# Kernel tuning notes

Hardware: AMD Instinct MI355X
Metric: run time of the kernel (lower is better)

## Reference

```python
"""Two-layer bidirectional hybrid encoder trunk with parallel head groups.

Each layer is a pre-RMSNorm residual block modulated by a per-sequence conditioning
vector c (adaLN shift / scale / gate). One combined input projection feeds three
parallel token mixers that all read the same modulated input:
  A) LongNet-style dilated sliding-window attention with ALiBi; three (window, dilation)
     branches (128,1), (512,4), (2048,16) merged by their softmax denominators,
  B) PoolFormer-style multi-scale centred mean pooling (windows 2,4,8,16) minus identity,
     per-group linear map and per-channel scale,
  C) NATTEN-style 2-D neighbourhood attention over a (ROWS x 64) token grid with a learned
     2-D relative position bias.
Mixer outputs are concatenated over head groups and sent through one output projection,
then a conditioned SwiGLU FFN follows. A final RMSNorm closes the trunk.

Inputs: x (BATCH, SEQ, D_MODEL), c (BATCH, D_MODEL), per-layer stacked weights.
Output: (BATCH, SEQ, D_MODEL).
"""
import jax, jax.numpy as jnp
from jax import lax
import numpy as np

D_MODEL = 1024
BATCH = 8
SEQ = 4096
DEPTH = 2

HEAD_DIM = 64
N_HEADS_A = 6
N_HEADS_C = 6
WIDTH_A = N_HEADS_A * HEAD_DIM
WIDTH_C = N_HEADS_C * HEAD_DIM
WIDTH_B = D_MODEL - WIDTH_A - WIDTH_C
POOL_WINDOWS = (2, 4, 8, 16)
N_POOL_GROUPS = len(POOL_WINDOWS)
POOL_GROUP_DIM = WIDTH_B // N_POOL_GROUPS
DILATED_CONFIGS = ((128, 1), (512, 4), (2048, 16))
GRID_W = 64
NA_ROWS_MAX = 8
NA_COLS = 16
D_FF = -(-(8 * D_MODEL) // (3 * 256)) * 256
PROJ_WIDTH = 3 * WIDTH_A + WIDTH_B + 3 * WIDTH_C
EPS = 1e-6
NEG = -1e30


def rmsnorm(x, g):
    xf = x.astype(jnp.float32)
    y = xf * lax.rsqrt(jnp.mean(xf * xf, axis=-1, keepdims=True) + EPS)
    return (y * g.astype(jnp.float32)).astype(x.dtype)


def to_heads(a, n_heads):
    b, s, _ = a.shape
    return a.reshape(b, s, n_heads, HEAD_DIM).transpose(0, 2, 1, 3)


def from_heads(a):
    b, h, s, d = a.shape
    return a.transpose(0, 2, 1, 3).reshape(b, s, h * d)


def dilated_window_branch(q, k, v, slopes, window, dil):
    """Bidirectional dilated window: query t attends to t + j*dil, |j| <= window/(2*dil).
    Positions are regrouped by t mod dil so the pattern becomes a banded window of
    +-half positions inside each residue subsequence, evaluated on 3-block bands.
    Returns normalised output (B,H,S,hd) and log-sum-exp (B,H,S), both float32."""
    B, H, S, hd = q.shape
    half = window // (2 * dil)
    blk = half
    chunk = dil * blk
    L = -(-S // chunk) * chunk
    n = L // dil
    nb = n // blk

    def prep(a):
        a = jnp.pad(a, ((0, 0), (0, 0), (0, L - S), (0, 0)))
        a = a.reshape(B, H, n, dil, hd).transpose(0, 1, 3, 2, 4)
        return a.reshape(B, H, dil, nb, blk, hd)

    def band(a):
        z = jnp.zeros_like(a[:, :, :, :1])
        prev = jnp.concatenate([z, a[:, :, :, :-1]], axis=3)
        nxt = jnp.concatenate([a[:, :, :, 1:], z], axis=3)
        return jnp.concatenate([prev, a, nxt], axis=4)

    qb = prep(q)
    kn = band(prep(k))
    vn = band(prep(v))

    qi = jnp.arange(nb)[:, None] * blk + jnp.arange(blk)[None, :]
    ki = (jnp.arange(nb)[:, None] - 1) * blk + jnp.arange(3 * blk)[None, :]
    rel = ki[:, None, :] - qi[:, :, None]
    kpos = ki[None] * dil + jnp.arange(dil)[:, None, None]
    kvalid = (ki >= 0)[None] & (kpos < S)
    allowed = (jnp.abs(rel) <= half)[None] & kvalid[:, :, None, :]
    dist = (jnp.abs(rel) * dil).astype(jnp.float32)

    s = jnp.einsum('bhrnqd,bhrnkd->bhrnqk', qb, kn,
                   preferred_element_type=jnp.float32) * (hd ** -0.5)
    s = s - slopes[None, :, None, None, None, None] * dist[None, None, None]
    s = jnp.where(allowed[None, None], s, NEG)
    m = jnp.max(s, axis=-1, keepdims=True)
    p = jnp.exp(s - m)
    den = jnp.sum(p, axis=-1)
    o = jnp.einsum('bhrnqk,bhrnkd->bhrnqd', p.astype(v.dtype), vn,
                   preferred_element_type=jnp.float32) / den[..., None]
    lse = m[..., 0] + jnp.log(den)
    o = o.reshape(B, H, dil, n, hd).transpose(0, 1, 3, 2, 4).reshape(B, H, L, hd)[:, :, :S]
    lse = lse.reshape(B, H, dil, n).transpose(0, 1, 3, 2).reshape(B, H, L)[:, :, :S]
    return o, lse


def dilated_mixture_attention(q, k, v):
    """LongNet mixture of dilations: branch outputs weighted by their softmax denominators."""
    n_h = q.shape[1]
    slopes = 2.0 ** (-8.0 * (jnp.arange(n_h, dtype=jnp.float32) + 1.0) / n_h)
    outs, lses = [], []
    for window, dil in DILATED_CONFIGS:
        o, lse = dilated_window_branch(q, k, v, slopes, window, dil)
        outs.append(o)
        lses.append(lse)
    w = jax.nn.softmax(jnp.stack(lses, axis=0), axis=0)
    return jnp.sum(w[..., None] * jnp.stack(outs, axis=0), axis=0)


def neighbourhood_attention(q, k, v, rpb):
    """2-D neighbourhood attention on the (ROWS, GRID_W) grid; window min(8,ROWS) x 16,
    clamped inside the grid; key/value rows gathered per query row; rpb (H, 15, 31)."""
    B, H, S, hd = q.shape
    R = S // GRID_W
    wr = min(NA_ROWS_MAX, R)
    q = q.reshape(B, H, R, GRID_W, hd)
    k = k.reshape(B, H, R, GRID_W, hd)
    v = v.reshape(B, H, R, GRID_W, hd)
    rows = jnp.arange(R)
    rstart = jnp.clip(rows - wr // 2, 0, R - wr)
    krow = rstart[:, None] + jnp.arange(wr)[None, :]
    kg = k[:, :, krow]
    vg = v[:, :, krow]
    cols = jnp.arange(GRID_W)
    cstart = jnp.clip(cols - NA_COLS // 2, 0, GRID_W - NA_COLS)
    col_in = (cols[None, :] >= cstart[:, None]) & (cols[None, :] < cstart[:, None] + NA_COLS)
    s = jnp.einsum('bhrqd,bhrikd->bhrqik', q, kg,
                   preferred_element_type=jnp.float32) * (hd ** -0.5)
    dr = krow - rows[:, None] + (NA_ROWS_MAX - 1)
    dc = jnp.clip(cols[None, :] - cols[:, None] + NA_COLS - 1, 0, 2 * NA_COLS - 2)
    bias = rpb[:, dr[:, None, :, None], dc[None, :, None, :]]
    s = s + bias[None].astype(jnp.float32)
    s = jnp.where(col_in[:, None, :], s, NEG)
    p = jax.nn.softmax(s, axis=(-2, -1))
    o = jnp.einsum('bhrqik,bhrikd->bhrqd', p.astype(v.dtype), vg,
                   preferred_element_type=jnp.float32)
    return o.reshape(B, H, S, hd)


def multiscale_pool(u, w_pool, pool_scale):
    """Centred mean pooling (valid positions only) minus identity, per-group linear, per-channel scale.
    u: (B,S,WIDTH_B); w_pool: (G,gd,gd); pool_scale: (WIDTH_B,)."""
    B, S, _ = u.shape
    uf = u.astype(jnp.float32)
    csum = jnp.concatenate([jnp.zeros((B, 1, WIDTH_B), jnp.float32), jnp.cumsum(uf, axis=1)], axis=1)
    t = jnp.arange(S)
    outs = []
    for g, w in enumerate(POOL_WINDOWS):
        lo = jnp.clip(t - w // 2, 0, S - 1)
        hi = jnp.clip(t + w // 2 - 1, 0, S - 1)
        seg = csum[:, :, g * POOL_GROUP_DIM:(g + 1) * POOL_GROUP_DIM]
        tot = seg[:, hi + 1] - seg[:, lo]
        cnt = (hi - lo + 1).astype(jnp.float32)
        outs.append(tot / cnt[None, :, None])
    pooled = jnp.concatenate(outs, axis=-1) - uf
    pooled = pooled.reshape(B, S, N_POOL_GROUPS, POOL_GROUP_DIM)
    y = jnp.einsum('bsgc,gcd->bsgd', pooled, w_pool.astype(jnp.float32)).reshape(B, S, WIDTH_B)
    return y * pool_scale.astype(jnp.float32)


def setup_inputs(seed: int = 0) -> dict:
    key = jax.random.key(seed)
    ks = jax.random.split(key, 16)
    f32 = jnp.float32
    nrm = lambda k, shape, sc: jax.random.normal(k, shape, f32) * sc
    return {
        "x": nrm(ks[0], (BATCH, SEQ, D_MODEL), 1.0),
        "c": nrm(ks[1], (BATCH, D_MODEL), 1.0),
        "w_ada": nrm(ks[2], (DEPTH, D_MODEL, 6 * D_MODEL), D_MODEL ** -0.5),
        "b_ada": nrm(ks[3], (DEPTH, 6 * D_MODEL), 0.02),
        "norm_mix": 1.0 + nrm(ks[4], (DEPTH, D_MODEL), 0.05),
        "w_in": nrm(ks[5], (DEPTH, D_MODEL, PROJ_WIDTH), D_MODEL ** -0.5),
        "norm_a_out": 1.0 + nrm(ks[6], (DEPTH, WIDTH_A), 0.05),
        "norm_c_out": 1.0 + nrm(ks[7], (DEPTH, WIDTH_C), 0.05),
        "w_pool": nrm(ks[8], (DEPTH, N_POOL_GROUPS, POOL_GROUP_DIM, POOL_GROUP_DIM), POOL_GROUP_DIM ** -0.5),
        "pool_scale": 1.0 + nrm(ks[9], (DEPTH, WIDTH_B), 0.1),
        "rpb": nrm(ks[10], (DEPTH, N_HEADS_C, 2 * NA_ROWS_MAX - 1, 2 * NA_COLS - 1), 0.1),
        "w_out": nrm(ks[11], (DEPTH, D_MODEL, D_MODEL), D_MODEL ** -0.5),
        "norm_ffn": 1.0 + nrm(ks[12], (DEPTH, D_MODEL), 0.05),
        "w_ffn_in": nrm(ks[13], (DEPTH, D_MODEL, 2 * D_FF), D_MODEL ** -0.5),
        "w_ffn_out": nrm(ks[14], (DEPTH, D_FF, D_MODEL), D_FF ** -0.5),
        "norm_final": 1.0 + nrm(ks[15], (D_MODEL,), 0.05),
    }


def reference(x, c, w_ada, b_ada, norm_mix, w_in, norm_a_out, norm_c_out, w_pool,
              pool_scale, rpb, w_out, norm_ffn, w_ffn_in, w_ffn_out, norm_final):
    dt = x.dtype
    c_act = jax.nn.silu(c)
    splits = np.cumsum([WIDTH_A, WIDTH_A, WIDTH_A, WIDTH_B, WIDTH_C, WIDTH_C]).tolist()
    for l in range(DEPTH):
        mod = c_act @ w_ada[l] + b_ada[l]
        sh1, sc1, g1, sh2, sc2, g2 = jnp.split(mod, 6, axis=-1)

        h = rmsnorm(x, norm_mix[l]) * (1.0 + sc1[:, None]) + sh1[:, None]
        z = h @ w_in[l]
        qa, ka, va, ub, qc, kc, vc = jnp.split(z, splits, axis=-1)

        oa = dilated_mixture_attention(to_heads(qa, N_HEADS_A), to_heads(ka, N_HEADS_A),
                                       to_heads(va, N_HEADS_A))
        oa = rmsnorm(from_heads(oa), norm_a_out[l]).astype(dt)
        ob = multiscale_pool(ub, w_pool[l], pool_scale[l]).astype(dt)
        oc = neighbourhood_attention(to_heads(qc, N_HEADS_C), to_heads(kc, N_HEADS_C),
                                     to_heads(vc, N_HEADS_C), rpb[l])
        oc = rmsnorm(from_heads(oc), norm_c_out[l]).astype(dt)

        mix = jnp.concatenate([oa, ob, oc], axis=-1) @ w_out[l]
        x = x + g1[:, None] * mix

        h2 = rmsnorm(x, norm_ffn[l]) * (1.0 + sc2[:, None]) + sh2[:, None]
        gate, up = jnp.split(h2 @ w_ffn_in[l], 2, axis=-1)
        ffn = (jax.nn.silu(gate) * up) @ w_ffn_out[l]
        x = x + g2[:, None] * ffn
    return rmsnorm(x, norm_final)
```

## Files before the change

### kernel.hip

```cpp
#include <hip/hip_runtime.h>
#include <hip/hip_cooperative_groups.h>
#include <cstdio>
#include <cstdint>
namespace cg = cooperative_groups;
#ifndef MK_PER_PHASE
#define MK_PER_PHASE 0
#endif
namespace pg8 {
#define PG8_LAS __attribute__((address_space(3)))
typedef unsigned short bf16_t;
typedef short bf16x8 __attribute__((ext_vector_type(8)));
typedef float f32x4 __attribute__((ext_vector_type(4)));
typedef unsigned u32x4 __attribute__((ext_vector_type(4)));
constexpr int BM = 256, BK = 64, HALF = 128, HTB = HALF * BK * 2  , STAGE_BYTES = 8 * HTB, NXCD = 8, WGM = 8;

__host__ __device__ __forceinline__ int lds_byte(int r, int c) { const int st = (r >> 4) * 2 + (c >> 5), rr = r & 15, cc = c & 31, ob = rr * 64 + cc * 2; return st * 1024 + (ob ^ (((ob >> 9) & 1) << 5)); }
__host__ __device__ __forceinline__ void stage_rc(int b, int& R, int& C) { const int st = b / 1024, sb = b % 1024, swz = sb ^ (((sb >> 9) & 1) << 5); R = (st >> 1) * 16 + swz / 64; C = (st & 1) * 32 + (swz % 64) / 2; }
__host__ __device__ __forceinline__ int perm32(int rho) { const int n = rho >> 4, i = rho & 15; return 8 * (i >> 2) + 4 * n + (i & 3); }

struct Unit { int pm, pn; };
struct Gemm { const bf16_t* A; const bf16_t* Bt; int M, N, K; };

struct StaticOrder {
    int nM, nN, nwg, G, c;
// ... 184 lines not shown
            for (int b = 0; b < 2; ++b)
#pragma unroll
                for (int m = 0; m < 4; ++m)
#pragma unroll
                    for (int n = 0; n < 2; ++n) acc[a][b][m][n] = (f32x4){0.f, 0.f, 0.f, 0.f};
        cur = nxt; cA = nA; cB = nB; ++ui;
        if constexpr (ALIGN_EPI) { if (wr == 1) PG8_BAR; }
    }
    PG8_WAIT_V(0);
    if constexpr (!ALIGN_EPI) { if (wr == 0) PG8_BAR; }
    PG8_BAR;
    if constexpr (Epi::AFTER_DRAIN) { E.fused(acc, cur, wr, wc, fr, fq, lds, wid, lane); S.done(cur); }
#undef PG8_SA
#undef PG8_SB
#undef PG8_STAGE
#undef PG8_LDA
#undef PG8_LDB
#undef PG8_MMA
#undef PG8_WAIT_V
#undef PG8_WAIT_L
#undef PG8_BAR
#undef PG8_SCHED
}
}

#define LAS __attribute__((address_space(3)))
typedef unsigned short bf16_t;
typedef short bf16x8 __attribute__((ext_vector_type(8)));
typedef short s16x4 __attribute__((ext_vector_type(4)));
typedef float f32x4 __attribute__((ext_vector_type(4)));
typedef float f32x16 __attribute__((ext_vector_type(16)));
typedef unsigned u32x4 __attribute__((ext_vector_type(4)));
typedef unsigned u32x2 __attribute__((ext_vector_type(2)));

constexpr int NWAVES = 8, NTHR = 512;
constexpr int NB = 8, SEQ = 4096, DM = 1024, MTOK = NB * SEQ, PW = 2560, FF = 2816, NLAYER = 2;
constexpr int LDS_BYTES = 147456;
constexpr float EPS = 1e-6f, LOG2E = 1.4426950408889634f, LN2 = 0.6931471805599453f;
constexpr size_t MiB = 1u << 20;
constexpr size_t WS_MOD = 0;
constexpr size_t WS_BAR = 512 * 1024;
constexpr size_t WS_W = 1 * MiB, W_LAYER = 24 * MiB;
constexpr size_t W_IN = 0, W_OUT = 5 * MiB, W_FI = 7 * MiB, W_FO = 18 * MiB;
constexpr size_t WS_H = 49 * MiB;
constexpr size_t WS_Z = 113 * MiB;
constexpr size_t ZSEG = (size_t)48 * 4096 * 64;
constexpr size_t WS_MIX = 273 * MiB;
constexpr size_t WS_ACT = 113 * MiB;
constexpr size_t WS_OBR = 337 * MiB, OBR_STRIDE = 24 * MiB;
constexpr size_t WS_LSE = 433 * MiB;
constexpr size_t WS_X = 440 * MiB;
constexpr size_t WS_END = 504 * MiB;
static_assert(WS_ACT + (size_t)MTOK * FF * 2 <= WS_OBR && WS_Z + (size_t)MTOK * PW * 2 <= WS_MIX && W_FO + (size_t)DM * FF * 2 <= W_LAYER, "ws map");

__device__ __forceinline__ float wave_sum(float v) {
#pragma unroll
    for (int o = 1; o < 64; o <<= 1) v += __shfl_xor(v, o);
    return v;
}
__device__ __forceinline__ unsigned f2bf(float f) { unsigned u = __builtin_bit_cast(unsigned, f); return (u + 0x7fffu + ((u >> 16) & 1u)) >> 16; }
__device__ __forceinline__ unsigned pk2(float lo, float hi) { return f2bf(lo) | (f2bf(hi) << 16); }
__device__ __forceinline__ float bf_lo(unsigned w) { return __builtin_bit_cast(float, w << 16); }
__device__ __forceinline__ float bf_hi(unsigned w) { return __builtin_bit_cast(float, w & 0xffff0000u); }
#define LDS_WAIT() asm volatile("s_waitcnt lgkmcnt(0)" ::: "memory")

struct Args {
    const float *x, *c, *w_ada, *b_ada, *norm_mix, *w_in, *norm_a_out, *norm_c_out, *w_pool, *pool_scale, *rpb, *w_out, *norm_ffn, *w_ffn_in, *w_ffn_out, *norm_final;
    float* out; unsigned char* ws; int ph_lo, ph_hi;
};

template <bool SWG>
__device__ __forceinline__ void transpose_item(const float* W, int K, int N, bf16_t* WT, LAS float* scr, int item, int lane) {
    const int nblk = N / 32, kb = item / nblk, nb = item % nblk, k0 = 64 * kb, n0 = 32 * nb;
    int d0 = n0;
    if (SWG) { const int bj = n0 / FF, j = n0 % FF; d0 = 256 * (j / 128) + 128 * bj + (j % 128); }
    float tv[32];
#pragma unroll
    for (int i = 0; i < 32; ++i) tv[i] = W[(size_t)(k0 + 2 * i + (lane >> 5)) * N + n0 + (lane & 31)];
#pragma unroll
    for (int i = 0; i < 32; ++i) scr[(2 * i + (lane >> 5)) * 33 + (lane & 31)] = tv[i];
    LDS_WAIT();
    const int c = lane & 7;
#pragma unroll
    for (int j = 0; j < 4; ++j) { const int n = (lane >> 3) + 8 * j; const LAS float* s = scr + (8 * c) * 33 + n;
        u32x4 o; o.x = pk2(s[0 * 33], s[1 * 33]); o.y = pk2(s[2 * 33], s[3 * 33]); o.z = pk2(s[4 * 33], s[5 * 33]); o.w = pk2(s[6 * 33], s[7 * 33]);
        *(u32x4*)(WT + (size_t)(d0 + n) * K + k0 + 8 * c) = o; }
    LDS_WAIT();
}

__device__ __forceinline__ void phase_p0(const Args& a, LAS unsigned char* lds, int tid, int lane, int wave) {
    float* mod = (float*)(a.ws + WS_MOD);
    for (int item = blockIdx.x; item < 192; item += gridDim.x) {
        LAS float* sc = (LAS float*)lds;
        LAS float* red = (LAS float*)(lds + 32768);
        for (int i = tid; i < 8192; i += NTHR) { const float v = a.c[i]; sc[(i & 1023) * 8 + (i >> 10)] = v / (1.0f + __expf(-v)); }
        __syncthreads();
        const int l = item / 96, cb = item % 96, col = cb * 64 + lane;
        const float* wp = a.w_ada + (size_t)l * DM * 6144 + (size_t)(wave * 128) * 6144 + col;
        float acc0 = 0.f, acc1 = 0.f, acc2 = 0.f, acc3 = 0.f, acc4 = 0.f, acc5 = 0.f, acc6 = 0.f, acc7 = 0.f;
#pragma unroll 16
        for (int k = 0; k < 128; ++k) {
            const float w = wp[(size_t)k * 6144];
            const f32x4 s0 = *(const LAS f32x4*)(sc + (wave * 128 + k) * 8), s1 = *(const LAS f32x4*)(sc + (wave * 128 + k) * 8 + 4);
            acc0 += w * s0[0]; acc1 += w * s0[1]; acc2 += w * s0[2]; acc3 += w * s0[3]; acc4 += w * s1[0]; acc5 += w * s1[1]; acc6 += w * s1[2]; acc7 += w * s1[3];
        }
        red[(wave * 8 + 0) * 64 + lane] = acc0; red[(wave * 8 + 1) * 64 + lane] = acc1; red[(wave * 8 + 2) * 64 + lane] = acc2; red[(wave * 8 + 3) * 64 + lane] = acc3;
        red[(wave * 8 + 4) * 64 + lane] = acc4; red[(wave * 8 + 5) * 64 + lane] = acc5; red[(wave * 8 + 6) * 64 + lane] = acc6; red[(wave * 8 + 7) * 64 + lane] = acc7;
        __syncthreads();
        { const int b = wave; float s = 0.f;
#pragma unroll
          for (int w = 0; w < 8; ++w) s += red[(w * 8 + b) * 64 + lane];
          mod[((size_t)l * NB + b) * 6144 + col] = s + a.b_ada[(size_t)l * 6144 + col]; }
        __syncthreads();
    }
    LAS float* scr = (LAS float*)(lds + wave * 16384);
    const int gw = blockIdx.x * NWAVES + wave, NGW = gridDim.x * NWAVES;
    constexpr int I_IN = (DM / 64) * (PW / 32), I_OUT = (DM / 64) * (DM / 32), I_FI = (DM / 64) * (2 * FF / 32), I_FO = (FF / 64) * (DM / 32), I_L = I_IN + I_OUT + I_FI + I_FO;
    for (int it = gw; it < NLAYER * I_L; it += NGW) {
        const int l = it / I_L; int r = it % I_L;
        unsigned char* wl = a.ws + WS_W + (size_t)l * W_LAYER;
        if (r < I_IN) { transpose_item<false>(a.w_in + (size_t)l * DM * PW, DM, PW, (bf16_t*)(wl + W_IN), scr, r, lane); continue; } r -= I_IN;
        if (r < I_OUT) { transpose_item<false>(a.w_out + (size_t)l * DM * DM, DM, DM, (bf16_t*)(wl + W_OUT), scr, r, lane); continue; } r -= I_OUT;
        if (r < I_FI) { transpose_item<true>(a.w_ffn_in + (size_t)l * DM * 2 * FF, DM, 2 * FF, (bf16_t*)(wl + W_FI), scr, r, lane); continue; } r -= I_FI;
        transpose_item<false>(a.w_ffn_out + (size_t)l * FF * DM, FF, DM, (bf16_t*)(wl + W_FO), scr, r, lane);
    }
}

template <bool FINAL>
__device__ __forceinline__ void norm_rows(const float* X, const float* g, const float* sc, const float* sh, bf16_t* H, float* outF, int gw, int NGW, int lane) {
    for (int m = 2 * gw; m < MTOK; m += 2 * NGW) {
        const f32x4* xr = (const f32x4*)(X + (size_t)m * DM) + lane;
        f32x4 v[2][4]; float s0 = 0.f, s1 = 0.f;
#pragma unroll
        for (int j = 0; j < 4; ++j) { v[0][j] = xr[64 * j]; v[1][j] = xr[256 + 64 * j]; }
#pragma unroll
        for (int j = 0; j < 4; ++j) { s0 += (v[0][j][0] * v[0][j][0] + v[0][j][1] * v[0][j][1]) + (v[0][j][2] * v[0][j][2] + v[0][j][3] * v[0][j][3]);
                                      s1 += (v[1][j][0] * v[1][j][0] + v[1][j][1] * v[1][j][1]) + (v[1][j][2] * v[1][j][2] + v[1][j][3] * v[1][j][3]); }
        const float rstd0 = 1.0f / sqrtf(wave_sum(s0) * (1.0f / DM) + EPS), rstd1 = 1.0f / sqrtf(wave_sum(s1) * (1.0f / DM) + EPS);
        const int b = m >> 12;
#pragma unroll
        for (int j = 0; j < 4; ++j) { const int col = 4 * lane + 256 * j; const f32x4 gv = *(const f32x4*)(g + col);
            f32x4 y0 = v[0][j] * rstd0 * gv, y1 = v[1][j] * rstd1 * gv;
            if (FINAL) { *(f32x4*)(outF + (size_t)m * DM + col) = y0; *(f32x4*)(outF + (size_t)(m + 1) * DM + col) = y1; }
            else { const f32x4 scv = *(const f32x4*)(sc + (size_t)b * 6144 + col) + 1.0f, shv = *(const f32x4*)(sh + (size_t)b * 6144 + col);
                y0 = y0 * scv + shv; y1 = y1 * scv + shv; u32x2 w0, w1; w0.x = pk2(y0[0], y0[1]); w0.y = pk2(y0[2], y0[3]); w1.x = pk2(y1[0], y1[1]); w1.y = pk2(y1[2], y1[3]);
                *(u32x2*)(H + (size_t)m * DM + col) = w0; *(u32x2*)(H + (size_t)(m + 1) * DM + col) = w1; } }
    }
}


template <bool FINAL>
__device__ __forceinline__ void norm_rows_bf(const bf16_t* X, const float* g, const float* sc, const float* sh, bf16_t* H, float* outF, int gw, int NGW, int lane) {
    constexpr int NR = 4;
    for (int m = NR * gw; m < MTOK; m += NR * NGW) {
        const u32x4* xr = (const u32x4*)(X + (size_t)m * DM) + lane;
        u32x4 raw[NR][2];
#pragma unroll
        for (int r = 0; r < NR; ++r) { raw[r][0] = xr[128 * r]; raw[r][1] = xr[128 * r + 64]; }
        float ss[NR];
#pragma unroll
        for (int r = 0; r < NR; ++r) { ss[r] = 0.f;
#pragma unroll
            for (int j = 0; j < 2; ++j)
#pragma unroll
                for (int e = 0; e < 4; ++e) { const unsigned w = raw[r][j][e]; const float lo = bf_lo(w), hi = bf_hi(w); ss[r] += lo * lo + hi * hi; } }
        float rstd[NR];
#pragma unroll
        for (int r = 0; r < NR; ++r) rstd[r] = 1.0f / sqrtf(wave_sum(ss[r]) * (1.0f / DM) + EPS);
        const int b = m >> 12;
#pragma unroll
        for (int j = 0; j < 2; ++j) { const int col = 8 * lane + 512 * j;
            float gg[8], aa[8], bb[8];
#pragma unroll
            for (int q = 0; q < 2; ++q) { const f32x4 gv = *(const f32x4*)(g + col + 4 * q);
                f32x4 scv = (f32x4){0.f, 0.f, 0.f, 0.f}, shv = scv;
                if (!FINAL) { scv = *(const f32x4*)(sc + (size_t)b * 6144 + col + 4 * q); shv = *(const f32x4*)(sh + (size_t)b * 6144 + col + 4 * q); }
#pragma unroll
                for (int e = 0; e < 4; ++e) { gg[4 * q + e] = gv[e]; aa[4 * q + e] = 1.0f + scv[e]; bb[4 * q + e] = shv[e]; } }
#pragma unroll
            for (int r = 0; r < NR; ++r) {
                float y[8];
#pragma unroll
                for (int e = 0; e < 4; ++e) { const unsigned w = raw[r][j][e]; y[2 * e] = bf_lo(w) * rstd[r] * gg[2 * e]; y[2 * e + 1] = bf_hi(w) * rstd[r] * gg[2 * e + 1]; }
                if (!FINAL) {
#pragma unroll
                    for (int e = 0; e < 8; ++e) y[e] = y[e] * aa[e] + bb[e]; }
                if (FINAL) { float* o = outF + (size_t)(m + r) * DM + col; *(f32x4*)o = (f32x4){y[0], y[1], y[2], y[3]}; *(f32x4*)(o + 4) = (f32x4){y[4], y[5], y[6], y[7]}; }
                else { u32x4 w; w.x = pk2(y[0], y[1]); w.y = pk2(y[2], y[3]); w.z = pk2(y[4], y[5]); w.w = pk2(y[6], y[7]); *(u32x4*)(H + (size_t)(m + r) * DM + col) = w; } } }
    }
}
__device__ __forceinline__ void pool_phase(const Args& a, int l, LAS unsigned char* lds, int tid) {
    const bf16_t* UB = (const bf16_t*)(a.ws + WS_Z) + 6 * ZSEG; bf16_t* MIX = (bf16_t*)(a.ws + WS_MIX);
    LAS bf16_t* us = (LAS bf16_t*)lds;
    LAS float* pl = (LAS float*)(lds + 40960);
    const int G = gridDim.x; int unit = blockIdx.x;
    if (unit >= 512) return;
    const int gd = tid & 255, g = gd >> 6, d = gd & 63, th = tid >> 8, hw = 1 << g, c = gd;
    float wp[64];
    { const float* wpp = a.w_pool + (size_t)l * 4 * 4096 + (size_t)g * 4096 + d;
#pragma unroll
      for (int cc = 0; cc < 64; ++cc) wp[cc] = wpp[cc * 64]; }
    const float psc = a.pool_scale[l * 256 + gd];
    u32x4 pre[5];
#define POOL_LOAD(unit_) do { const int b_ = (unit_) >> 6, t0_ = ((unit_) & 63) * 64; _Pragma("unroll") for (int i_ = 0; i_ < 5; ++i_) { const int q_ = tid + NTHR * i_, rr_ = q_ >> 5, ch_ = q_ & 31, t_ = t0_ - 8 + rr_; \
        pre[i_] = (u32x4){0u, 0u, 0u, 0u}; if (t_ >= 0 && t_ < SEQ) pre[i_] = *(const u32x4*)(UB + (size_t)(b_ * SEQ + t_) * 256 + ch_ * 8); } } while (0)
    POOL_LOAD(unit);
#define US(row_) __builtin_bit_cast(float, (unsigned)us[(row_) * 256 + c] << 16)
    for (; unit < 512; unit += G) {
        const int b = unit >> 6, t0 = (unit & 63) * 64;
        __syncthreads();
#pragma unroll
        for (int i = 0; i < 5; ++i) { const int q = tid + NTHR * i, rr = q >> 5, ch = q & 31; *(LAS u32x4*)(us + rr * 256 + ch * 8) = pre[i]; }
        __syncthreads();
        if (unit + G < 512) POOL_LOAD(unit + G);
        { const int tt0 = th * 32; float s = 0.f;
          for (int q = tt0 + 8 - hw; q <= tt0 + 8 + hw - 1; ++q) s += US(q);
          for (int tt = tt0; tt < tt0 + 32; tt += 4) {
              float av[4], bv[4], cv[4], ic[4];
#pragma unroll
              for (int e = 0; e < 4; ++e) { av[e] = US(tt + e + 8 + hw); bv[e] = US(tt + e + 8 - hw); cv[e] = US(tt + e + 8);
                  const int t = t0 + tt + e; int lo = t - hw; if (lo < 0) lo = 0; int hi = t + hw - 1; if (hi > SEQ - 1) hi = SEQ - 1; ic[e] = __builtin_amdgcn_rcpf((float)(hi - lo + 1)); }
#pragma unroll
              for (int e = 0; e < 4; ++e) { pl[(tt + e) * 260 + c] = s * ic[e] - cv[e]; s += av[e] - bv[e]; } } }
        __syncthreads();
        for (int tt = th * 32; tt < th * 32 + 32; tt += 2) { const LAS f32x4* pr0 = (const LAS f32x4*)(pl + tt * 260 + g * 64); const LAS f32x4* pr1 = (const LAS f32x4*)(pl + (tt + 1) * 260 + g * 64);
            float acc0 = 0.f, acc1 = 0.f, acc2 = 0.f, acc3 = 0.f;
#pragma unroll
            for (int c4 = 0; c4 < 16; ++c4) { const f32x4 p = pr0[c4], q = pr1[c4];
                acc0 += p[0] * wp[4 * c4] + p[1] * wp[4 * c4 + 1]; acc1 += p[2] * wp[4 * c4 + 2] + p[3] * wp[4 * c4 + 3];
                acc2 += q[0] * wp[4 * c4] + q[1] * wp[4 * c4 + 1]; acc3 += q[2] * wp[4 * c4 + 2] + q[3] * wp[4 * c4 + 3]; }
            MIX[(size_t)(b * SEQ + t0 + tt) * DM + 384 + gd] = (bf16_t)f2bf((acc0 + acc1) * psc);
            MIX[(size_t)(b * SEQ + t0 + tt + 1) * DM + 384 + gd] = (bf16_t)f2bf((acc2 + acc3) * psc); }
    }
#undef US
#undef POOL_LOAD
    __syncthreads();
}

constexpr int VP = 144;
constexpr int KT_OFF = 0, VT_OFF = 384 * VP, RPB_OFF = 2 * 384 * VP;
static_assert(RPB_OFF + 6 * 15 * 31 * 4 <= 131072, "attention LDS map");
struct PassDesc { int mode, b, h, ls, res, i0, r0, sub; };
#define D_KRLO(d_) rstart_of((d_).r0)
#define D_KRHI(d_) (rstart_of((d_).r0 + 3) + 7)
__device__ __forceinline__ int rstart_of(int r) { int s = r - 4; return s < 0 ? 0 : (s > 56 ? 56 : s); }
__device__ __forceinline__ s16x4 vtr(const LAS unsigned char* p) { return __builtin_bit_cast(s16x4, __builtin_amdgcn_ds_read_tr16_b64_v4i16((LAS s16x4*)p)); }
constexpr int NA_UNITS = 48 * 3 * 16, NC_UNITS = 48 * 16;

__device__ __forceinline__ void get_pass(int s, int nA, PassDesc& d) {
    const int x = blockIdx.x & 7, li = blockIdx.x >> 3, G = gridDim.x; const bool xa = (G == 256);
    d.mode = 0; d.b = 0; d.h = 0; d.ls = 0; d.res = 0; d.i0 = 0; d.r0 = 0; d.sub = 0;
    if (s < nA) { const int ia = xa ? li + 32 * s : (int)blockIdx.x + s * G, bh = (xa ? 6 * x : 0) + ia / 48, u = ia % 48, br = u >> 4, q = u & 15; d.mode = 0; d.b = bh / 6; d.h = bh % 6; d.ls = 2 * br;
        const int cpr = 16 >> d.ls;
        d.res = q / cpr; d.i0 = (q % cpr) * 256; }
    else { const int c = s - nA, ic = xa ? li + 32 * (c >> 1) : (int)blockIdx.x + (c >> 1) * G, bh = (xa ? 6 * x : 0) + ic / 16, quad = ic & 15; d.mode = 1; d.b = bh / 6; d.h = bh % 6; d.sub = c & 1; d.r0 = 4 * quad; }
}
__device__ __forceinline__ int pass_qtok(const PassDesc& d, int wave, int lane) {
    const int r = lane & 31;
    return d.mode == 0 ? (((d.i0 + 32 * wave + r) << d.ls) + d.res) : ((d.r0 + 2 * (wave >> 2) + (r >> 4)) * 64 + 16 * (wave & 3) + (r & 15));
}
__device__ __forceinline__ void attn_load_kv(const PassDesc& d, const bf16_t* Z, int tid, u32x4 (&kr)[6], u32x4 (&vr)[6]) {
    const bf16_t* Kb = Z + (size_t)(d.mode == 0 ? 1 : 4) * ZSEG + (size_t)(d.b * 6 + d.h) * SEQ * 64;
    const int n = SEQ >> d.ls;
#pragma unroll
    for (int i = 0; i < 6; ++i) { const int q = tid + NTHR * i, row = q >> 3, ch = q & 7; int tok;
        if (d.mode == 0) { int j = d.i0 - 64 + row; j = j < 0 ? 0 : (j > n - 1 ? n - 1 : j); tok = (j << d.ls) + d.res; }
        else { const int krhi_ = D_KRHI(d); int kr_ = D_KRLO(d) + 6 * d.sub + (row >> 6); kr_ = kr_ > krhi_ ? krhi_ : kr_; tok = kr_ * 64 + (row & 63); }
        const bf16_t* p = Kb + tok * 64 + ch * 8; kr[i] = *(const u32x4*)p; vr[i] = *(const u32x4*)(p + ZSEG); }
}
__device__ __forceinline__ void attn_load_q(const PassDesc& d, const bf16_t* Z, int wave, int lane, bf16x8 (&qf)[4]) {
    const bf16_t* qp = Z + (size_t)(d.mode == 0 ? 0 : 3) * ZSEG + ((size_t)(d.b * 6 + d.h) * SEQ + pass_qtok(d, wave, lane)) * 64 + 8 * (lane >> 5);
#pragma unroll
    for (int s = 0; s < 4; ++s) qf[s] = *(const bf16x8*)(qp + 16 * s);
}
__device__ __forceinline__ void attn_stage(LAS unsigned char* lds, int tid, const u32x4 (&kr)[6], const u32x4 (&vr)[6]) {
#pragma unroll
    for (int i = 0; i < 6; ++i) { const int q = tid + NTHR * i, row = q >> 3, ch = q & 7;
        *(LAS u32x4*)(lds + KT_OFF + row * VP + ch * 16) = kr[i]; *(LAS u32x4*)(lds + VT_OFF + row * VP + ch * 16) = vr[i]; }
}

template <int MODE>
__device__ __forceinline__ void attn_compute(const PassDesc& d, LAS unsigned char* lds, const LAS float* rpbl, const bf16x8 (&qf)[4], float& m, float& l, f32x16& o0, f32x16& o1, int wave, int lane) {
    const int r = lane & 31, hh = lane >> 5;
    const int n = SEQ >> d.ls, qi = d.i0 + 32 * wave + r;
    const float slope2 = exp2f(-8.0f * (float)(d.h + 1) / 6.0f) * LOG2E * (float)(1 << d.ls);
    const int pair = wave >> 2, g = wave & 3, rq = d.r0 + 2 * pair + (r >> 4), cq = 16 * g + (r & 15);
    int cstart = cq - 8; cstart = cstart < 0 ? 0 : (cstart > 48 ? 48 : cstart);
    const int rs = rstart_of(rq), kc0 = (g == 0) ? 0 : (g == 1 ? 8 : (g == 2 ? 24 : 32));
    const int wlo = rstart_of(d.r0 + 2 * pair), whi = rstart_of(d.r0 + 2 * pair + 1) + 7;
    constexpr int NST = (MODE == 0) ? 5 : 6;
    int s_lo = NST, s_hi = 0;
#pragma unroll
    for (int st = 0; st < NST; ++st) { bool act;
        if (MODE == 0) { const int jb_ = d.i0 - 64 + 32 * (wave + st); act = !(jb_ + 31 < 0 || jb_ >= n); }
        else { const int kr_ = D_KRLO(d) + 6 * d.sub + st; act = !(kr_ > D_KRHI(d) || kr_ < wlo || kr_ > whi); }
        if (act) { s_lo = st < s_lo ? st : s_lo; s_hi = st + 1; } }
    if (s_lo >= s_hi) return;
#define ATT_ROWBASE(st_) ((MODE == 0) ? 32 * (wave + (st_)) : 64 * (st_) + kc0)
#define ATT_QK(dst_, st_) do { const LAS unsigned char* kp_ = lds + KT_OFF + (ATT_ROWBASE(st_) + r) * VP + 16 * hh; bf16x8 kf_[4]; \
        _Pragma("unroll") for (int s_ = 0; s_ < 4; ++s_) kf_[s_] = *(const LAS bf16x8*)(kp_ + 32 * s_); \
        _Pragma("unroll") for (int i_ = 0; i_ < 16; ++i_) dst_[i_] = 0.f; \
        _Pragma("unroll") for (int s_ = 0; s_ < 4; ++s_) dst_ = __builtin_amdgcn_mfma_f32_32x32x16_bf16(kf_[s_], qf[s_], dst_, 0, 0, 0); } while (0)
    f32x16 sa; ATT_QK(sa, s_lo);
#pragma unroll 1
    for (int st = s_lo; st < s_hi; ++st) {
        const int rowbase = ATT_ROWBASE(st), jb = d.i0 - 64 + rowbase, krow = D_KRLO(d) + 6 * d.sub + st;
        f32x16 sn = sa;
        if (st + 1 < s_hi) ATT_QK(sn, st + 1);
        float sv[16]; float mloc = -1e30f;
        typedef float f32x2 __attribute__((ext_vector_type(2)));
        if (MODE == 0) {
            const float rel0 = (float)(jb + 4 * hh - qi);
            const float lo = fmaxf(-64.0f, (float)(-qi)), hi = fminf(64.0f, (float)(n - 1 - qi)), mid = 0.5f * (lo + hi), hwid = 0.5f * (hi - lo);
            const f32x2 r2 = (f32x2){rel0, rel0}, m2 = (f32x2){rel0 - mid, rel0 - mid}, ns2 = (f32x2){-slope2, -slope2};
#pragma unroll
            for (int i = 0; i < 16; i += 2) { const f32x2 c2 = (f32x2){(float)((i & 3) + 8 * (i >> 2)), (float)(((i + 1) & 3) + 8 * ((i + 1) >> 2))};
                const f32x2 rel = r2 + c2, rc = m2 + c2; const f32x2 ar = (f32x2){__builtin_fabsf(rel.x), __builtin_fabsf(rel.y)};
                const f32x2 s2 = ar * ns2 + (f32x2){sa[i], sa[i + 1]};
                sv[i] = (__builtin_fabsf(rc.x) <= hwid) ? s2.x : -1e30f; sv[i + 1] = (__builtin_fabsf(rc.y) <= hwid) ? s2.y : -1e30f; }
        } else {
            const LAS float* bp = rpbl + (d.h * 15 + (krow - rq + 7)) * 31 + (kc0 + 4 * hh - cq + 15);
            float bias[16];
#pragma unroll
            for (int i = 0; i < 16; ++i) bias[i] = bp[(i & 3) + 8 * (i >> 2)];
            const bool rok = (krow >= rs) && (krow <= rs + 7); const float cm = rok ? (float)(cstart - kc0 - 4 * hh) + 7.5f : 1e9f;
#pragma unroll
            for (int i = 0; i < 16; ++i) { const float ci = (float)((i & 3) + 8 * (i >> 2)); const float s = sa[i] + bias[i]; sv[i] = (__builtin_fabsf(ci - cm) <= 7.5f) ? s : -1e30f; }
        }
#pragma unroll
        for (int i = 0; i < 16; ++i) mloc = fmaxf(mloc, sv[i]);
        mloc = fmaxf(mloc, __shfl_xor(mloc, 32));
        const float mn = fmaxf(m, mloc), alpha = __builtin_amdgcn_exp2f(m - mn); m = mn;
        float ps = 0.f;
#pragma unroll
        for (int i = 0; i < 16; ++i) { sv[i] = __builtin_amdgcn_exp2f(sv[i] - mn); ps += sv[i]; }
        l = l * alpha + ps;
#pragma unroll
        for (int i = 0; i < 16; ++i) { o0[i] *= alpha; o1[i] *= alpha; }
        bf16x8 pb[2];
#pragma unroll
        for (int s2 = 0; s2 < 2; ++s2) { u32x4 w; w.x = pg8::cvt_pk_bf16(sv[8 * s2 + 0], sv[8 * s2 + 1]); w.y = pg8::cvt_pk_bf16(sv[8 * s2 + 2], sv[8 * s2 + 3]);
            w.z = pg8::cvt_pk_bf16(sv[8 * s2 + 4], sv[8 * s2 + 5]); w.w = pg8::cvt_pk_bf16(sv[8 * s2 + 6], sv[8 * s2 + 7]); pb[s2] = __builtin_bit_cast(bf16x8, w); }
        { const LAS unsigned char* vb = lds + VT_OFF + (rowbase + 4 * hh + ((lane & 15) >> 2)) * VP + (16 * (r >> 4) + 4 * (lane & 3)) * 2;
#pragma unroll
          for (int s2 = 0; s2 < 2; ++s2) {
              const s16x4 a00 = vtr(vb + (16 * s2) * VP), a01 = vtr(vb + (16 * s2 + 8) * VP), a10 = vtr(vb + (16 * s2) * VP + 64), a11 = vtr(vb + (16 * s2 + 8) * VP + 64);
              const bf16x8 A0 = (bf16x8){a00[0], a00[1], a00[2], a00[3], a01[0], a01[1], a01[2], a01[3]}, A1 = (bf16x8){a10[0], a10[1], a10[2], a10[3], a11[0], a11[1], a11[2], a11[3]};
              o0 = __builtin_amdgcn_mfma_f32_32x32x16_bf16(A0, pb[s2], o0, 0, 0, 0);
              o1 = __builtin_amdgcn_mfma_f32_32x32x16_bf16(A1, pb[s2], o1, 0, 0, 0); } }
        sa = sn;
    }
#undef ATT_QK
#undef ATT_ROWBASE
}
__device__ __forceinline__ void attn_final(const Args& a, const PassDesc& d, float m, float l, const f32x16& o0, const f32x16& o1, int wave, int lane) {
    const int hh = lane >> 5, tq = pass_qtok(d, wave, lane);
    const float lt = l + __shfl_xor(l, 32), inv = 1.0f / lt;
    const int slot = d.mode == 0 ? (d.ls >> 1) : 3;
    bf16_t* op = (bf16_t*)(a.ws + WS_OBR + (size_t)slot * OBR_STRIDE) + ((size_t)d.b * SEQ + tq) * 384 + d.h * 64 + 4 * hh;
#pragma unroll
    for (int g4 = 0; g4 < 4; ++g4) {
        u32x2 w0, w1; w0.x = pk2(o0[4 * g4] * inv, o0[4 * g4 + 1] * inv); w0.y = pk2(o0[4 * g4 + 2] * inv, o0[4 * g4 + 3] * inv);
        w1.x = pk2(o1[4 * g4] * inv, o1[4 * g4 + 1] * inv); w1.y = pk2(o1[4 * g4 + 2] * inv, o1[4 * g4 + 3] * inv);
        *(u32x2*)(op + 8 * g4) = w0; *(u32x2*)(op + 32 + 8 * g4) = w1; }
    if (d.mode == 0 && hh == 0) ((float*)(a.ws + WS_LSE))[((size_t)(d.ls >> 1) * MTOK + (size_t)d.b * SEQ + tq) * 6 + d.h] = (m + __log2f(lt)) * LN2;
}

__device__ __forceinline__ void phase_mix(const Args& a, int l, LAS unsigned char* lds, int tid, int lane, int wave) {
    pool_phase(a, l, lds, tid);
    LAS float* rpbl = (LAS float*)(lds + RPB_OFF);
    for (int i = tid; i < 6 * 15 * 31; i += NTHR) rpbl[i] = a.rpb[(size_t)l * 2790 + i] * LOG2E;
    const bf16_t* Z = (const bf16_t*)(a.ws + WS_Z);
    const int G = gridDim.x, bx = blockIdx.x;
    const int nA = (G == 256) ? 9 : (bx < NA_UNITS ? (NA_UNITS - bx + G - 1) / G : 0), nC = (G == 256) ? 3 : (bx < NC_UNITS ? (NC_UNITS - bx + G - 1) / G : 0), npass = nA + 2 * nC;
    PassDesc cur, nxt; u32x4 kr[6], vr[6]; bf16x8 qc[4];
    float m = -1e30f, lsum = 0.f; f32x16 o0, o1;
#pragma unroll
    for (int i = 0; i < 16; ++i) { o0[i] = 0.f; o1[i] = 0.f; }
    get_pass(0, nA, cur); nxt = cur;
    if (npass > 0) { attn_load_kv(cur, Z, tid, kr, vr); attn_load_q(cur, Z, wave, lane, qc); }
#pragma unroll 1
    for (int s = 0; s < npass; ++s) {
        __syncthreads();
        attn_stage(lds, tid, kr, vr);
        __syncthreads();
// ... 194 lines not shown
```

Baseline: 2.057 ms.

## Use MFMA for pooling group-linear map and prefetch norm rows

The pooling phase's per-group 64x64 linear map moves from scalar FMAs, with weights held in registers, onto bf16 MFMA 32x32x16 instructions. Weights are staged once into LDS as bf16 and the pooled activations are stored to LDS as bf16 instead of fp32. Separately, the bf16 RMSNorm row loop now prefetches the next row group's data into registers while the current one is processed. This cuts VALU work and register pressure, at the cost of rounding the pooled values and weights to bf16 before the matmul and extra registers for the prefetch buffer.

Measured after the change: 2.017 ms. 1.02x faster.

```diff
diff --git a/kernel.hip b/kernel.hip
--- a/kernel.hip
+++ b/kernel.hip
@@ -360,11 +360,14 @@
 template <bool FINAL>
 __device__ __forceinline__ void norm_rows_bf(const bf16_t* X, const float* g, const float* sc, const float* sh, bf16_t* H, float* outF, int gw, int NGW, int lane) {
     constexpr int NR = 4;
+    u32x4 raw[NR][2], nxt[NR][2];
+    { const int m = NR * gw; if (m < MTOK) { const u32x4* xr = (const u32x4*)(X + (size_t)m * DM) + lane;
+#pragma unroll
+        for (int r = 0; r < NR; ++r) { raw[r][0] = xr[128 * r]; raw[r][1] = xr[128 * r + 64]; } } }
     for (int m = NR * gw; m < MTOK; m += NR * NGW) {
-        const u32x4* xr = (const u32x4*)(X + (size_t)m * DM) + lane;
-        u32x4 raw[NR][2];
-#pragma unroll
-        for (int r = 0; r < NR; ++r) { raw[r][0] = xr[128 * r]; raw[r][1] = xr[128 * r + 64]; }
+        { const int mn = m + NR * NGW < MTOK ? m + NR * NGW : m; const u32x4* xn = (const u32x4*)(X + (size_t)mn * DM) + lane;
+#pragma unroll
+          for (int r = 0; r < NR; ++r) { nxt[r][0] = xn[128 * r]; nxt[r][1] = xn[128 * r + 64]; } }
         float ss[NR];
 #pragma unroll
         for (int r = 0; r < NR; ++r) { ss[r] = 0.f;
@@ -395,20 +398,24 @@
                     for (int e = 0; e < 8; ++e) y[e] = y[e] * aa[e] + bb[e]; }
                 if (FINAL) { float* o = outF + (size_t)(m + r) * DM + col; *(f32x4*)o = (f32x4){y[0], y[1], y[2], y[3]}; *(f32x4*)(o + 4) = (f32x4){y[4], y[5], y[6], y[7]}; }
                 else { u32x4 w; w.x = pk2(y[0], y[1]); w.y = pk2(y[2], y[3]); w.z = pk2(y[4], y[5]); w.w = pk2(y[6], y[7]); *(u32x4*)(H + (size_t)(m + r) * DM + col) = w; } } }
+#pragma unroll
+        for (int r = 0; r < NR; ++r) { raw[r][0] = nxt[r][0]; raw[r][1] = nxt[r][1]; }
     }
 }
 __device__ __forceinline__ void pool_phase(const Args& a, int l, LAS unsigned char* lds, int tid) {
     const bf16_t* UB = (const bf16_t*)(a.ws + WS_Z) + 6 * ZSEG; bf16_t* MIX = (bf16_t*)(a.ws + WS_MIX);
+    constexpr int PLP = 528, WTP = 144;
     LAS bf16_t* us = (LAS bf16_t*)lds;
-    LAS float* pl = (LAS float*)(lds + 40960);
+    LAS unsigned char* plb = lds + 40960;
+    LAS unsigned char* wt = lds + 40960 + 64 * PLP;
+    static_assert(40960 + 64 * PLP + 256 * WTP <= 131072, "pool LDS map");
     const int G = gridDim.x; int unit = blockIdx.x;
     if (unit >= 512) return;
-    const int gd = tid & 255, g = gd >> 6, d = gd & 63, th = tid >> 8, hw = 1 << g, c = gd;
-    float wp[64];
-    { const float* wpp = a.w_pool + (size_t)l * 4 * 4096 + (size_t)g * 4096 + d;
-#pragma unroll
-      for (int cc = 0; cc < 64; ++cc) wp[cc] = wpp[cc * 64]; }
-    const float psc = a.pool_scale[l * 256 + gd];
+    const int c = tid & 255, g = c >> 6, th = tid >> 8, hw = 1 << g;
+    const int wave = tid >> 6, lane = tid & 63, r = lane & 31, hh = lane >> 5, mg = wave & 3, mt = wave >> 2;
+    { const float* wp = a.w_pool + (size_t)l * 4 * 4096;
+      for (int i = tid; i < 4 * 4096; i += NTHR) { const int gg = i >> 12, cc = (i >> 6) & 63, dd = i & 63; *(LAS bf16_t*)(wt + (gg * 64 + dd) * WTP + cc * 2) = (bf16_t)f2bf(wp[i]); } }
+    const float psc0 = a.pool_scale[l * 256 + mg * 64 + r], psc1 = a.pool_scale[l * 256 + mg * 64 + 32 + r];
     u32x4 pre[5];
 #define POOL_LOAD(unit_) do { const int b_ = (unit_) >> 6, t0_ = ((unit_) & 63) * 64; _Pragma("unroll") for (int i_ = 0; i_ < 5; ++i_) { const int q_ = tid + NTHR * i_, rr_ = q_ >> 5, ch_ = q_ & 31, t_ = t0_ - 8 + rr_; \
         pre[i_] = (u32x4){0u, 0u, 0u, 0u}; if (t_ >= 0 && t_ < SEQ) pre[i_] = *(const u32x4*)(UB + (size_t)(b_ * SEQ + t_) * 256 + ch_ * 8); } } while (0)
@@ -429,16 +436,20 @@
               for (int e = 0; e < 4; ++e) { av[e] = US(tt + e + 8 + hw); bv[e] = US(tt + e + 8 - hw); cv[e] = US(tt + e + 8);
                   const int t = t0 + tt + e; int lo = t - hw; if (lo < 0) lo = 0; int hi = t + hw - 1; if (hi > SEQ - 1) hi = SEQ - 1; ic[e] = __builtin_amdgcn_rcpf((float)(hi - lo + 1)); }
 #pragma unroll
-              for (int e = 0; e < 4; ++e) { pl[(tt + e) * 260 + c] = s * ic[e] - cv[e]; s += av[e] - bv[e]; } } }
+              for (int e = 0; e < 4; ++e) { *(LAS bf16_t*)(plb + (tt + e) * PLP + c * 2) = (bf16_t)f2bf(s * ic[e] - cv[e]); s += av[e] - bv[e]; } } }
         __syncthreads();
-        for (int tt = th * 32; tt < th * 32 + 32; tt += 2) { const LAS f32x4* pr0 = (const LAS f32x4*)(pl + tt * 260 + g * 64); const LAS f32x4* pr1 = (const LAS f32x4*)(pl + (tt + 1) * 260 + g * 64);
-            float acc0 = 0.f, acc1 = 0.f, acc2 = 0.f, acc3 = 0.f;
-#pragma unroll
-            for (int c4 = 0; c4 < 16; ++c4) { const f32x4 p = pr0[c4], q = pr1[c4];
-                acc0 += p[0] * wp[4 * c4] + p[1] * wp[4 * c4 + 1]; acc1 += p[2] * wp[4 * c4 + 2] + p[3] * wp[4 * c4 + 3];
-                acc2 += q[0] * wp[4 * c4] + q[1] * wp[4 * c4 + 1]; acc3 += q[2] * wp[4 * c4 + 2] + q[3] * wp[4 * c4 + 3]; }
-            MIX[(size_t)(b * SEQ + t0 + tt) * DM + 384 + gd] = (bf16_t)f2bf((acc0 + acc1) * psc);
-            MIX[(size_t)(b * SEQ + t0 + tt + 1) * DM + 384 + gd] = (bf16_t)f2bf((acc2 + acc3) * psc); }
+        {
+          const LAS unsigned char* ap = plb + (32 * mt + r) * PLP + (mg * 64 + 8 * hh) * 2;
+          const LAS unsigned char* bp = wt + (mg * 64 + r) * WTP + (8 * hh) * 2;
+          f32x16 y0, y1;
+#pragma unroll
+          for (int i = 0; i < 16; ++i) { y0[i] = 0.f; y1[i] = 0.f; }
+#pragma unroll
+          for (int s4 = 0; s4 < 4; ++s4) { const bf16x8 af = *(const LAS bf16x8*)(ap + 32 * s4), b0 = *(const LAS bf16x8*)(bp + 32 * s4), b1 = *(const LAS bf16x8*)(bp + 32 * WTP + 32 * s4);
+              y0 = __builtin_amdgcn_mfma_f32_32x32x16_bf16(af, b0, y0, 0, 0, 0); y1 = __builtin_amdgcn_mfma_f32_32x32x16_bf16(af, b1, y1, 0, 0, 0); }
+          bf16_t* op = MIX + (size_t)(b * SEQ + t0 + 32 * mt + 4 * hh) * DM + 384 + mg * 64 + r;
+#pragma unroll
+          for (int i = 0; i < 16; ++i) { const int tk = (i & 3) + 8 * (i >> 2); op[(size_t)tk * DM] = (bf16_t)f2bf(y0[i] * psc0); op[(size_t)tk * DM + 32] = (bf16_t)f2bf(y1[i] * psc1); } }
     }
 #undef US
 #undef POOL_LOAD
```
